# Kernel optimization log

Measured on AMD Instinct MI355X. Metric: run time of the kernel, lower is better.

Reference implementation:

```python
"""Hybrid streaming-encoder trunk: 4 layers, YOCO-style dual path.

Layers 0..N_A-1 (mixer A): macaron half SwiGLU -> [chunked gMLP spatial gating | 4-head memory
cross-attention] -> macaron half SwiGLU.
The stream after the last A layer (including its second half-FFN) is normalised once and projected
once into the shared stick-breaking K/V, used by every B layer.
Layers N_A..DEPTH-1 (mixer B): macaron half SwiGLU -> [stick-breaking attention over the shared
K/V | 4-head memory cross-attention] -> macaron half SwiGLU.
Each token-mixing sub-layer uses one combined input projection whose columns are split among its
head groups, and one output projection over the concatenated group outputs.
Final RMSNorm.

Inputs : x (BATCH, SEQ, D_MODEL) float32, mem (BATCH, N_MEM, D_MODEL) float32, plus weights.
Output : (BATCH, SEQ, D_MODEL).
"""
import jax, jax.numpy as jnp
from jax import lax
import numpy as np

D_MODEL = 1024
BATCH = 2
SEQ = 8192
DEPTH = 4

CHUNK = 64
N_A = DEPTH // 2
N_B = DEPTH - N_A
N_MEM = 256
MEM_HEADS = 4
MEM_HEAD_DIM = D_MODEL // 16
MEM_W = MEM_HEADS * MEM_HEAD_DIM
GM_W = D_MODEL - MEM_W
GM_GROUPS = 6
GM_GC = GM_W // GM_GROUPS
GM_CHUNK = 128
SB_W = D_MODEL - MEM_W
SB_HEAD_DIM = 64
SB_HEADS = SB_W // SB_HEAD_DIM
SB_BLOCK = 128
D_FF = 2816
EPS = 1e-6


def rms_norm(x, g):
    xf = x.astype(jnp.float32)
    r = lax.rsqrt(jnp.mean(xf * xf, axis=-1, keepdims=True) + EPS)
    return (xf * r).astype(x.dtype) * g


def half_swiglu(x, g, w_gate, w_up, w_down):
    h = rms_norm(x, g)
    return (jax.nn.silu(h @ w_gate) * (h @ w_up)) @ w_down


def memory_attention(q, mem_kv):
    b, s, _ = q.shape
    k, v = jnp.split(mem_kv, 2, axis=-1)
    q = q.reshape(b, s, MEM_HEADS, MEM_HEAD_DIM)
    k = k.reshape(b, N_MEM, MEM_HEADS, MEM_HEAD_DIM)
    v = v.reshape(b, N_MEM, MEM_HEADS, MEM_HEAD_DIM)
    scores = jnp.einsum('bshd,bmhd->bhsm', q, k).astype(jnp.float32) * (MEM_HEAD_DIM ** -0.5)
    p = jax.nn.softmax(scores, axis=-1).astype(v.dtype)
    return jnp.einsum('bhsm,bmhd->bshd', p, v).reshape(b, s, MEM_W)


def gmlp_chunk_mask():
    pos = np.arange(GM_CHUNK)
    return jnp.asarray((pos[None, :] // CHUNK) <= (pos[:, None] // CHUNK))


def gmlp_spatial_gating(u, v, v_gain, w_s, b_s):
    b, s, _ = u.shape
    v = rms_norm(v, v_gain)
    vb = v.reshape(b, s // GM_CHUNK, GM_CHUNK, GM_GROUPS, GM_GC)
    w = jnp.where(gmlp_chunk_mask()[None], w_s, 0.0).astype(v.dtype)
    mixed = jnp.einsum('gts,bnsgc->bntgc', w, vb) + b_s.T[None, None, :, :, None]
    return u * mixed.reshape(b, s, GM_W)


def stick_breaking_attention(q, k, v):
    b, s, h, d = q.shape
    nblk = s // SB_BLOCK
    qb = q.reshape(b, nblk, SB_BLOCK, h, d).transpose(1, 0, 2, 3, 4)
    starts = jnp.arange(nblk, dtype=jnp.int32) * SB_BLOCK
    key_pos = jnp.arange(s, dtype=jnp.int32)
    scale = d ** -0.5

    def block(args):
        qi, start = args
        z = jnp.einsum('bqhd,bkhd->bhqk', qi, k).astype(jnp.float32) * scale
        qpos = start + jnp.arange(SB_BLOCK, dtype=jnp.int32)
        causal = key_pos[None, :] < qpos[:, None]
        log_beta = jax.nn.log_sigmoid(z)
        log_one_minus = jnp.where(causal, jax.nn.log_sigmoid(-z), 0.0)
        suffix = lax.cumsum(log_one_minus, axis=3, reverse=True) - log_one_minus
        a = jnp.where(causal, jnp.exp(log_beta + suffix), 0.0).astype(v.dtype)
        return jnp.einsum('bhqk,bkhd->bqhd', a, v)

    out = lax.map(block, (qb, starts))
    return out.transpose(1, 0, 2, 3, 4).reshape(b, s, h * d)


def setup_inputs(seed: int = 0) -> dict:
    key = jax.random.key(seed)
    ks = iter(jax.random.split(key, 32))
    f32 = jnp.float32

    def w(shape, fan_in):
        return jax.random.normal(next(ks), shape, f32) * (fan_in ** -0.5)

    def gain(shape):
        return 1.0 + 0.02 * jax.random.normal(next(ks), shape, f32)

    return {
        "x": jax.random.normal(next(ks), (BATCH, SEQ, D_MODEL), f32),
        "mem": jax.random.normal(next(ks), (BATCH, N_MEM, D_MODEL), f32),
        "ffn1_norm": gain((DEPTH, D_MODEL)),
        "ffn1_w_gate": w((DEPTH, D_MODEL, D_FF), D_MODEL),
        "ffn1_w_up": w((DEPTH, D_MODEL, D_FF), D_MODEL),
        "ffn1_w_down": w((DEPTH, D_FF, D_MODEL), D_FF),
        "mix_norm": gain((DEPTH, D_MODEL)),
        "ffn2_norm": gain((DEPTH, D_MODEL)),
        "ffn2_w_gate": w((DEPTH, D_MODEL, D_FF), D_MODEL),
        "ffn2_w_up": w((DEPTH, D_MODEL, D_FF), D_MODEL),
        "ffn2_w_down": w((DEPTH, D_FF, D_MODEL), D_FF),
        "mem_norm": gain((D_MODEL,)),
        "w_mem_kv": w((DEPTH, D_MODEL, 2 * MEM_W), D_MODEL),
        "a_w_in": w((N_A, D_MODEL, 2 * GM_W + MEM_W), D_MODEL),
        "a_v_norm": gain((N_A, GM_W)),
        "a_w_spatial": w((N_A, GM_GROUPS, GM_CHUNK, GM_CHUNK), GM_CHUNK),
        "a_b_spatial": gain((N_A, GM_GROUPS, GM_CHUNK)),
        "a_w_out": w((N_A, GM_W + MEM_W, D_MODEL), GM_W + MEM_W),
        "kv_norm": gain((D_MODEL,)),
        "w_kv": w((D_MODEL, 2 * SB_W), D_MODEL),
        "b_w_in": w((N_B, D_MODEL, SB_W + MEM_W), D_MODEL),
        "b_w_out": w((N_B, SB_W + MEM_W, D_MODEL), SB_W + MEM_W),
        "final_norm": gain((D_MODEL,)),
    }


def reference(x, mem, ffn1_norm, ffn1_w_gate, ffn1_w_up, ffn1_w_down, mix_norm,
              ffn2_norm, ffn2_w_gate, ffn2_w_up, ffn2_w_down, mem_norm, w_mem_kv,
              a_w_in, a_v_norm, a_w_spatial, a_b_spatial, a_w_out,
              kv_norm, w_kv, b_w_in, b_w_out, final_norm):
    b, s, _ = x.shape
    mem_h = rms_norm(mem, mem_norm)
    shared_k = shared_v = None
    for l in range(DEPTH):
        if l == N_A:
            kv = rms_norm(x, kv_norm) @ w_kv
            shared_k, shared_v = jnp.split(kv, 2, axis=-1)
            shared_k = shared_k.reshape(b, s, SB_HEADS, SB_HEAD_DIM)
            shared_v = shared_v.reshape(b, s, SB_HEADS, SB_HEAD_DIM)

        x = x + 0.5 * half_swiglu(x, ffn1_norm[l], ffn1_w_gate[l], ffn1_w_up[l], ffn1_w_down[l])

        h = rms_norm(x, mix_norm[l])
        mem_kv = mem_h @ w_mem_kv[l]
        if l < N_A:
            i = l
            proj = h @ a_w_in[i]
            uv = jax.nn.gelu(proj[..., :2 * GM_W])
            u, v = uv[..., :GM_W], uv[..., GM_W:]
            q_mem = proj[..., 2 * GM_W:]
            y_tok = gmlp_spatial_gating(u, v, a_v_norm[i], a_w_spatial[i], a_b_spatial[i])
            y = jnp.concatenate([y_tok, memory_attention(q_mem, mem_kv)], axis=-1)
            x = x + y @ a_w_out[i]
        else:
            j = l - N_A
            proj = h @ b_w_in[j]
            q_sb = proj[..., :SB_W].reshape(b, s, SB_HEADS, SB_HEAD_DIM)
            q_mem = proj[..., SB_W:]
            y_tok = stick_breaking_attention(q_sb, shared_k, shared_v)
            y = jnp.concatenate([y_tok, memory_attention(q_mem, mem_kv)], axis=-1)
            x = x + y @ b_w_out[j]

        x = x + 0.5 * half_swiglu(x, ffn2_norm[l], ffn2_w_gate[l], ffn2_w_up[l], ffn2_w_down[l])
    return rms_norm(x, final_norm)
```

## Files before the change

### kernel.hip

```cpp
#include <hip/hip_runtime.h>
#include <hip/hip_cooperative_groups.h>
#include <cstdio>
#include <cstdint>
namespace cg = cooperative_groups;
__device__ __forceinline__ int lane_id_opaque() { int l = __builtin_amdgcn_mbcnt_hi(~0u, __builtin_amdgcn_mbcnt_lo(~0u, 0u)); asm volatile("" : "+v"(l)); return l; }
namespace pg8 {
#define PG8_LAS __attribute__((address_space(3)))
typedef unsigned short bf16_t;
typedef short bf16x8 __attribute__((ext_vector_type(8)));
typedef float f32x4 __attribute__((ext_vector_type(4)));
typedef unsigned u32x4 __attribute__((ext_vector_type(4)));
constexpr int BM = 256, BK = 64, HALF = 128, HTB = HALF * BK * 2  , STAGE_BYTES = 8 * HTB, NXCD = 8, WGM = 8;

__host__ __device__ __forceinline__ int lds_byte(int r, int c) { const int st = (r >> 4) * 2 + (c >> 5), rr = r & 15, cc = c & 31, ob = rr * 64 + cc * 2; return st * 1024 + (ob ^ (((ob >> 9) & 1) << 5)); }
__host__ __device__ __forceinline__ void stage_rc(int b, int& R, int& C) { const int st = b / 1024, sb = b % 1024, swz = sb ^ (((sb >> 9) & 1) << 5); R = (st >> 1) * 16 + swz / 64; C = (st & 1) * 32 + (swz % 64) / 2; }
__host__ __device__ __forceinline__ int perm32(int rho) { const int n = rho >> 4, i = rho & 15; return 8 * (i >> 2) + 4 * n + (i & 3); }

struct Unit { int pm, pn, ord; };
struct Gemm { const bf16_t* A; const bf16_t* Bt; int M, N, K; };

struct StaticOrder {
    int nM, nN, nwg, G, c;
    __host__ __device__ void init(int M, int N, int G_, int c_) { nM = M / BM; nN = N / BM; nwg = nM * nN; G = G_; c = c_; }
    __host__ __device__ bool next(int i, Unit& u) const {
// ... 293 lines not shown
                const int row = row0 + ai * 128 + m * 16, b = row >> 13, s = row & 8191;
                const float rr = rtab[u.ord * 256 + (row & 255)];
                float ss = 0.f;
#pragma unroll
                for (int bj = 0; bj < 2; ++bj) {
                    float v[8];
#pragma unroll
                    for (int n = 0; n < 2; ++n)
#pragma unroll
                        for (int j = 0; j < 4; ++j) v[4 * n + j] = acc[ai][bj][m][n][j] * rr;
                    if (u.pn < 6) {
#pragma unroll
                        for (int e = 0; e < 8; ++e) v[e] = gelu_tanh_f(v[e]);
                    }
                    if (u.pn < 3) {
                        u32x4 w; w.x = pk2(v[0], v[1]); w.y = pk2(v[2], v[3]); w.z = pk2(v[4], v[5]); w.w = pk2(v[6], v[7]);
                        *(u32x4*)(U + (size_t)row * 768 + u.pn * 256 + bj * 128 + cw) = w;
                    } else if (u.pn < 6) {
                        const int cv = (u.pn - 3) * 256 + bj * 128 + cw;
                        bf16_t* vp = VTA + (((size_t)b * (SEQ / 128) + (s >> 7)) * 768 + cv) * 128 + (s & 127);
#pragma unroll
                        for (int e = 0; e < 8; e += 2) { ss += v[e] * v[e] + v[e + 1] * v[e + 1]; const unsigned p = pk2(v[e], v[e + 1]); vp[e * 128] = (bf16_t)(p & 0xffffu); vp[(e + 1) * 128] = (bf16_t)(p >> 16); }
                    } else {
                        u32x4 w; w.x = pk2(v[0], v[1]); w.y = pk2(v[2], v[3]); w.z = pk2(v[4], v[5]); w.w = pk2(v[6], v[7]);
                        *(u32x4*)(QM + (size_t)row * 256 + bj * 128 + cw) = w;
                    }
                }
                if (u.pn >= 3 && u.pn < 6) { ss += __shfl_xor(ss, 16); ss += __shfl_xor(ss, 32); if (fq == 0) sq_add(vsq + row, ss); }
            }
    }
};
struct EpiProjB {
    static constexpr bool PERM = true, AFTER_DRAIN = false;
    bf16_t* P; const LAS float* rtab;
    __device__ __forceinline__ void operator()(const f32x4 (&acc)[2][2][4][2], const Unit& u, int wr, int wc, int fr_in, int fq_in) const {
        int fr = fr_in, fq = fq_in; asm volatile("" : "+v"(fr), "+v"(fq));
        const int row0 = u.pm * 256 + wr * 64 + fr, col0 = u.pn * 256 + wc * 32 + 8 * fq;
#pragma unroll
        for (int ai = 0; ai < 2; ++ai)
#pragma unroll
            for (int m = 0; m < 4; ++m) {
                const int row = row0 + ai * 128 + m * 16;
                const float rr = rtab[u.ord * 256 + (row & 255)];
#pragma unroll
                for (int bj = 0; bj < 2; ++bj) {
                    const f32x4 v0 = acc[ai][bj][m][0] * rr, v1 = acc[ai][bj][m][1] * rr;
                    u32x4 w; w.x = pk2(v0[0], v0[1]); w.y = pk2(v0[2], v0[3]); w.z = pk2(v1[0], v1[1]); w.w = pk2(v1[2], v1[3]);
                    *(u32x4*)(P + (size_t)row * DM + col0 + bj * 128) = w;
                }
            }
    }
};
struct EpiMemKV {
    static constexpr bool PERM = true, AFTER_DRAIN = false;
    bf16_t* KM; bf16_t* VMT; const sq_t* memsq;
    __device__ __forceinline__ void operator()(const f32x4 (&acc)[2][2][4][2], const Unit& u, int wr, int wc, int fr_in, int fq_in) const {
        int fr = fr_in, fq = fq_in; asm volatile("" : "+v"(fr), "+v"(fq));
        const int row0 = u.pm * 256 + wr * 64 + fr;
#pragma unroll
        for (int ai = 0; ai < 2; ++ai)
#pragma unroll
            for (int m = 0; m < 4; ++m) {
                const int row = row0 + ai * 128 + m * 16, b = row >> 8, key = row & 255;
                const float rr = __builtin_amdgcn_rsqf(sq_read(memsq + row) * (1.f / 1024.f) + EPS);
#pragma unroll
                for (int bj = 0; bj < 2; ++bj) {
                    const int c = u.pn * 256 + bj * 128 + wc * 32 + 8 * fq, l = c >> 9, cc = c & 511;
                    float v[8];
#pragma unroll
                    for (int n = 0; n < 2; ++n)
#pragma unroll
                        for (int j = 0; j < 4; ++j) v[4 * n + j] = acc[ai][bj][m][n][j] * rr;
                    if (cc < 256) {
                        const int head = cc >> 6, d = cc & 63;
                        u32x4 w; w.x = pk2(v[0], v[1]); w.y = pk2(v[2], v[3]); w.z = pk2(v[4], v[5]); w.w = pk2(v[6], v[7]);
                        *(u32x4*)(KM + ((size_t)((l * 2 + b) * 4 + head) * 256 + key) * 64 + d) = w;
                    } else {
                        const int cv = cc - 256, head = cv >> 6, d = cv & 63;
                        bf16_t* vp = VMT + (((size_t)((l * 2 + b) * 4 + head) * 4 + (key >> 6)) * 64 + d) * 64 + (key & 63);
#pragma unroll
                        for (int e = 0; e < 8; e += 2) { const unsigned p = pk2(v[e], v[e + 1]); vp[e * 64] = (bf16_t)(p & 0xffffu); vp[(e + 1) * 64] = (bf16_t)(p >> 16); }
                    }
                }
            }
    }
};


__device__ __forceinline__ void tile_load(const bf16_t* __restrict__ g, size_t gstride, u32x4 (&r)[8], int lane) {
    const bf16_t* p = g + (size_t)(lane >> 3) * gstride + 8 * (lane & 7);
#pragma unroll
    for (int i = 0; i < 8; ++i) r[i] = *(const u32x4*)(p + (size_t)(8 * i) * gstride);
}
__device__ __forceinline__ void tile_store(LAS unsigned char* t, const u32x4 (&r)[8], int lane) {
#pragma unroll
    for (int i = 0; i < 8; ++i) { const int row = 8 * i + (lane >> 3); *(LAS u32x4*)(t + row * 128 + ((((lane & 7) ^ (row >> 1)) & 7) << 4)) = r[i]; }
}
__device__ __forceinline__ bf16x8 tile_frag(const LAS unsigned char* t, int row, int chunk) { return *(const LAS bf16x8*)(t + row * 128 + (((chunk ^ (row >> 1)) & 7) << 4)); }

__device__ __forceinline__ void qtile_to_frags(const bf16_t* __restrict__ g  , size_t pitch, LAS unsigned char* img  , bf16x8 (&qf)[4], int lane) {
    u32x4 r[4];
    const bf16_t* p = g + (size_t)(lane >> 3) * pitch + 8 * (lane & 7);
#pragma unroll
    for (int i = 0; i < 4; ++i) r[i] = *(const u32x4*)(p + (size_t)(8 * i) * pitch);
#pragma unroll
    for (int i = 0; i < 4; ++i) { const int row = 8 * i + (lane >> 3); *(LAS u32x4*)(img + row * 128 + ((((lane & 7) ^ (row >> 1)) & 7) << 4)) = r[i]; }
#pragma unroll
    for (int ks = 0; ks < 4; ++ks) qf[ks] = tile_frag(img, lane & 31, 2 * ks + (lane >> 5));
}
__device__ __forceinline__ void otile_store(const f32x16& o0, const f32x16& o1, float scale, LAS unsigned char* img  , bf16_t* __restrict__ g  , int lane) {
    const int q = lane & 31, h = lane >> 5;
#pragma unroll
    for (int g4 = 0; g4 < 4; ++g4) {
        u32x2 w0, w1;
        w0.x = pk2(o0[4 * g4] * scale, o0[4 * g4 + 1] * scale); w0.y = pk2(o0[4 * g4 + 2] * scale, o0[4 * g4 + 3] * scale);
        w1.x = pk2(o1[4 * g4] * scale, o1[4 * g4 + 1] * scale); w1.y = pk2(o1[4 * g4 + 2] * scale, o1[4 * g4 + 3] * scale);
        *(LAS u32x2*)(img + q * 128 + (((g4 ^ (q >> 1)) & 7) << 4) + 8 * h) = w0;
        *(LAS u32x2*)(img + q * 128 + ((((4 + g4) ^ (q >> 1)) & 7) << 4) + 8 * h) = w1;
    }
#pragma unroll
    for (int i = 0; i < 4; ++i) { const int row = 8 * i + (lane >> 3), c = lane & 7; const u32x4 v = *(const LAS u32x4*)(img + row * 128 + (((c ^ (row >> 1)) & 7) << 4)); *(u32x4*)(g + (size_t)row * DM + 8 * c) = v; }
}

__device__ __forceinline__ void sb_attn_wave(const bf16_t* __restrict__ P, const bf16_t* __restrict__ Kb, const bf16_t* __restrict__ VTb, bf16_t* __restrict__ Y, int b, int hd, int qb, int lane, LAS unsigned char* tl  ) {
    const int q = lane & 31, h = lane >> 5;
    const int kap = 16 * ((q >> 2) & 1) + (q & 3) + 4 * (q >> 3);
    const int qpos = qb * 32 + q;
    bf16x8 qf[4];
    const bf16_t* Kh = Kb + (size_t)(b * NH + hd) * SEQ * 64;
    const bf16_t* Vh = VTb + (size_t)(b * NH + hd) * 64 * SEQ;
    LAS unsigned char* Kt = tl; LAS unsigned char* Vt = tl + 8192;
    u32x4 rk[8], rv[8];
    { const int kf = ((qb * 32 + 31) >> 6) * 64; tile_load(Kh + (size_t)kf * 64, 64, rk, lane); tile_load(Vh + (size_t)kf * 64, 64, rv, lane); }
    qtile_to_frags(P + (size_t)(b * SEQ + qb * 32) * DM + hd * 64, DM, Vt, qf, lane);
    f32x16 o0, o1;
#pragma unroll
    for (int i = 0; i < 16; ++i) { o0[i] = 0.f; o1[i] = 0.f; }
    float carry = 1.f;
    const float c1 = 0.125f * 1.4426950408889634f;
    for (int kt = (qb * 32 + 31) >> 6; kt >= 0; --kt) {
        const int k0 = kt * 64;
        tile_store(Kt, rk, lane); tile_store(Vt, rv, lane);
        if (kt > 0) { tile_load(Kh + (size_t)(k0 - 64) * 64, 64, rk, lane); tile_load(Vh + (size_t)(k0 - 64) * 64, 64, rv, lane); }
        f32x16 s0, s1;
#pragma unroll
        for (int i = 0; i < 16; ++i) { s0[i] = 0.f; s1[i] = 0.f; }
#pragma unroll
        for (int ks = 0; ks < 4; ++ks) {
            const bf16x8 a0 = tile_frag(Kt, kap, 2 * ks + h), a1 = tile_frag(Kt, 32 + kap, 2 * ks + h);
            s0 = MFMA32(a0, qf[ks], s0); s1 = MFMA32(a1, qf[ks], s1);
        }
        const int kb0 = k0 + 16 * h, kb1 = kb0 + 32;
        float T0 = 1.f, T1 = 1.f;
        if (k0 + 64 <= qb * 32) {
#pragma unroll
            for (int r = 0; r < 16; ++r) {
                { const float t = ex2(-fmaxf(s0[r] * c1, -60.f)); const float be = rcpf_(1.f + t); s0[r] = be; T0 *= t * be; }
                { const float t = ex2(-fmaxf(s1[r] * c1, -60.f)); const float be = rcpf_(1.f + t); s1[r] = be; T1 *= t * be; }
            }
        } else {
#pragma unroll
            for (int r = 0; r < 16; ++r) {
                { const float z = s0[r] * c1; const float t = ex2(-fabsf(z)); const float rc = rcpf_(1.f + t), tr = t * rc; const bool cz = (kb0 + r < qpos); s0[r] = cz ? (z >= 0.f ? rc : tr) : 0.f; T0 *= cz ? (z >= 0.f ? tr : rc) : 1.f; }
                { const float z = s1[r] * c1; const float t = ex2(-fabsf(z)); const float rc = rcpf_(1.f + t), tr = t * rc; const bool cz = (kb1 + r < qpos); s1[r] = cz ? (z >= 0.f ? rc : tr) : 0.f; T1 *= cz ? (z >= 0.f ? tr : rc) : 1.f; }
            }
        }
        const float To0 = __shfl_xor(T0, 32), To1 = __shfl_xor(T1, 32);
        const float off1 = h ? 1.f : To1;
        const float off0 = h ? (To1 * T1) : (To0 * (T1 * To1));
        float run = carry * off1;
#pragma unroll
        for (int r = 15; r >= 0; --r) { const float be = s1[r]; s1[r] = be * run; run *= (1.f - be); }
        run = carry * off0;
#pragma unroll
        for (int r = 15; r >= 0; --r) { const float be = s0[r]; s0[r] = be * run; run *= (1.f - be); }
        carry *= (T0 * T1) * (To0 * To1);
#pragma unroll
        for (int s2 = 0; s2 < 2; ++s2) {
            u32x4 p0, p1;
            p0.x = pk2(s0[8 * s2 + 0], s0[8 * s2 + 1]); p0.y = pk2(s0[8 * s2 + 2], s0[8 * s2 + 3]); p0.z = pk2(s0[8 * s2 + 4], s0[8 * s2 + 5]); p0.w = pk2(s0[8 * s2 + 6], s0[8 * s2 + 7]);
            p1.x = pk2(s1[8 * s2 + 0], s1[8 * s2 + 1]); p1.y = pk2(s1[8 * s2 + 2], s1[8 * s2 + 3]); p1.z = pk2(s1[8 * s2 + 4], s1[8 * s2 + 5]); p1.w = pk2(s1[8 * s2 + 6], s1[8 * s2 + 7]);
            const bf16x8 pf0 = __builtin_bit_cast(bf16x8, p0), pf1 = __builtin_bit_cast(bf16x8, p1);
            const bf16x8 va00 = tile_frag(Vt, q, 2 * h + s2), va01 = tile_frag(Vt, 32 + q, 2 * h + s2);
            const bf16x8 va10 = tile_frag(Vt, q, 4 + 2 * h + s2), va11 = tile_frag(Vt, 32 + q, 4 + 2 * h + s2);
            o0 = MFMA32(va00, pf0, o0); o1 = MFMA32(va01, pf0, o1);
            o0 = MFMA32(va10, pf1, o0); o1 = MFMA32(va11, pf1, o1);
        }
        if (__all(carry < 1e-37f)) break;
    }
    otile_store(o0, o1, 1.f, Kt, Y + (size_t)(b * SEQ + qb * 32) * DM + hd * 64, lane);
}

__device__ __forceinline__ void mem_attn_wave(const bf16_t* __restrict__ Qrow  , int qpitch, const bf16_t* __restrict__ Km  , const bf16_t* __restrict__ Vm  ,
                                              bf16_t* __restrict__ Yrow  , int lane, LAS unsigned char* tl  ) {
    const int q = lane & 31, h = lane >> 5;
    const int kap = 16 * ((q >> 2) & 1) + (q & 3) + 4 * (q >> 3);
    bf16x8 qf[4];
    LAS unsigned char* Kt = tl; LAS unsigned char* Vt = tl + 8192;
    u32x4 rk[8], rv[8];
    tile_load(Km, 64, rk, lane); tile_load(Vm, 64, rv, lane);
    qtile_to_frags(Qrow, (size_t)qpitch, Vt, qf, lane);
    f32x16 o0, o1;
#pragma unroll
    for (int i = 0; i < 16; ++i) { o0[i] = 0.f; o1[i] = 0.f; }
    const float c1 = 0.125f * 1.4426950408889634f;
    float mrun = -3.0e38f, sum = 0.f;
#pragma unroll 1
    for (int t = 0; t < 4; ++t) {
        tile_store(Kt, rk, lane); tile_store(Vt, rv, lane);
        if (t < 3) { tile_load(Km + (size_t)(t + 1) * 64 * 64, 64, rk, lane); tile_load(Vm + (size_t)(t + 1) * 64 * 64, 64, rv, lane); }
        f32x16 s0, s1;
#pragma unroll
        for (int i = 0; i < 16; ++i) { s0[i] = 0.f; s1[i] = 0.f; }
#pragma unroll
        for (int ks = 0; ks < 4; ++ks) { s0 = MFMA32(tile_frag(Kt, kap, 2 * ks + h), qf[ks], s0); s1 = MFMA32(tile_frag(Kt, 32 + kap, 2 * ks + h), qf[ks], s1); }
        float mt = -3.0e38f;
#pragma unroll
        for (int i = 0; i < 16; ++i) mt = fmaxf(mt, fmaxf(s0[i], s1[i]));
        mt = fmaxf(mt, __shfl_xor(mt, 32));
        const float mnew = fmaxf(mrun, mt), alpha = ex2((mrun - mnew) * c1), mb = mnew * c1;
        mrun = mnew; sum *= alpha;
#pragma unroll
        for (int i = 0; i < 16; ++i) { const float p0 = ex2(s0[i] * c1 - mb), p1 = ex2(s1[i] * c1 - mb); s0[i] = p0; s1[i] = p1; sum += p0 + p1; o0[i] *= alpha; o1[i] *= alpha; }
#pragma unroll
        for (int s2 = 0; s2 < 2; ++s2) {
            u32x4 p0, p1;
            p0.x = pk2(s0[8 * s2 + 0], s0[8 * s2 + 1]); p0.y = pk2(s0[8 * s2 + 2], s0[8 * s2 + 3]); p0.z = pk2(s0[8 * s2 + 4], s0[8 * s2 + 5]); p0.w = pk2(s0[8 * s2 + 6], s0[8 * s2 + 7]);
            p1.x = pk2(s1[8 * s2 + 0], s1[8 * s2 + 1]); p1.y = pk2(s1[8 * s2 + 2], s1[8 * s2 + 3]); p1.z = pk2(s1[8 * s2 + 4], s1[8 * s2 + 5]); p1.w = pk2(s1[8 * s2 + 6], s1[8 * s2 + 7]);
            const bf16x8 pf0 = __builtin_bit_cast(bf16x8, p0), pf1 = __builtin_bit_cast(bf16x8, p1);
            o0 = MFMA32(tile_frag(Vt, q, 2 * h + s2), pf0, o0); o1 = MFMA32(tile_frag(Vt, 32 + q, 2 * h + s2), pf0, o1);
            o0 = MFMA32(tile_frag(Vt, q, 4 + 2 * h + s2), pf1, o0); o1 = MFMA32(tile_frag(Vt, 32 + q, 4 + 2 * h + s2), pf1, o1);
        }
    }
    sum += __shfl_xor(sum, 32);
    otile_store(o0, o1, 1.f / sum, Kt, Yrow, lane);
}

__device__ __forceinline__ void gmlp_wave(const float* __restrict__ Wg  , const float* __restrict__ bias  , const float* __restrict__ gain  ,
                                          const bf16_t* __restrict__ VT  , const sq_t* __restrict__ vsq  , const bf16_t* __restrict__ Ur  ,
                                          bf16_t* __restrict__ Yr  , int tblk, int lane, LAS float* rvs  , LAS unsigned char* tl  ) {
    const int q = lane & 31, h = lane >> 5;
    f32x16 X[4];
#pragma unroll
    for (int cb = 0; cb < 4; ++cb)
#pragma unroll
        for (int i = 0; i < 16; ++i) X[cb][i] = 0.f;
    const int nsh = tblk < 2 ? 1 : 2;
    u32x4 rk[8];
    tile_load(VT, 128, rk, lane);
    {
        f32x2v r; r.x = __builtin_amdgcn_rsqf(sq_read(vsq + 2 * lane) * (1.f / 768.f) + EPS); r.y = __builtin_amdgcn_rsqf(sq_read(vsq + 2 * lane + 1) * (1.f / 768.f) + EPS);
        *(LAS f32x2v*)(rvs + 2 * lane) = r; asm volatile("s_waitcnt lgkmcnt(0)" ::: "memory");
    }
    const float* wld = Wg + (32 * tblk + (lane >> 4)) * 128 + 4 * (lane & 15);
    f32x4 rw[8];
#pragma unroll
    for (int i = 0; i < 8; ++i) rw[i] = *(const f32x4*)(wld + (4 * i) * 128);
#pragma unroll 1
    for (int sh = 0; sh < nsh; ++sh) {
        bf16x8 af[4];
        {
            LAS unsigned char* wimg = tl + 8192;
#pragma unroll
            for (int i = 0; i < 8; ++i) { const int tl_ = 4 * i + (lane >> 4), rho = 2 * tl_ + ((lane >> 3) & 1); *(LAS f32x4*)(wimg + rho * 128 + ((((lane & 7) ^ tl_) & 7) << 4)) = rw[i]; }
            if (sh + 1 < nsh) {
#pragma unroll
                for (int i = 0; i < 8; ++i) rw[i] = *(const f32x4*)(wld + (4 * i) * 128 + 64 * (sh + 1));
            }
        }
#pragma unroll
        for (int k4 = 0; k4 < 4; ++k4) {
            const int ks = 4 * sh + k4;
            const LAS unsigned char* wr_ = tl + 8192 + (2 * q + (k4 >> 1)) * 128; const int c16 = 4 * (k4 & 1) + 2 * h;
            const f32x4 w0 = *(const LAS f32x4*)(wr_ + (((c16 ^ q) & 7) << 4)), w1 = *(const LAS f32x4*)(wr_ + ((((c16 + 1) ^ q) & 7) << 4));
            const f32x4 q0 = *(const LAS f32x4*)(rvs + 16 * ks + 8 * h), q1 = *(const LAS f32x4*)(rvs + 16 * ks + 8 * h + 4);
            u32x4 ap; ap.x = pk2(w0[0] * q0[0], w0[1] * q0[1]); ap.y = pk2(w0[2] * q0[2], w0[3] * q0[3]); ap.z = pk2(w1[0] * q1[0], w1[1] * q1[1]); ap.w = pk2(w1[2] * q1[2], w1[3] * q1[3]);
            af[k4] = __builtin_bit_cast(bf16x8, ap);
        }
#pragma unroll
        for (int ch = 0; ch < 2; ++ch) {
            LAS unsigned char* img = tl + ch * 8192;
            tile_store(img, rk, lane);
            if (ch == 0) tile_load(VT + 64 * 128 + 64 * sh, 128, rk, lane);
            else if (sh + 1 < nsh) tile_load(VT + 64 * (sh + 1), 128, rk, lane);
#pragma unroll
            for (int k4 = 0; k4 < 4; ++k4)
#pragma unroll
                for (int c2 = 0; c2 < 2; ++c2) X[2 * ch + c2] = MFMA32(af[k4], tile_frag(img, 32 * c2 + q, 2 * k4 + h), X[2 * ch + c2]);
        }
    }
    LAS float* mt = (LAS float*)tl;
    f32x4 bv[4];
#pragma unroll
    for (int g4 = 0; g4 < 4; ++g4) bv[g4] = *(const f32x4*)(bias + 32 * tblk + 8 * g4 + 4 * h);
#pragma unroll
    for (int cb = 0; cb < 4; ++cb) {
        const float gn = gain[32 * cb + q];
#pragma unroll
        for (int i = 0; i < 16; ++i) mt[((i & 3) + 8 * (i >> 2) + 4 * h) * 128 + 32 * cb + q] = gn * X[cb][i] + bv[i >> 2][i & 3];
    }
#pragma unroll
    for (int i8 = 0; i8 < 8; ++i8) {
        const int t = 4 * i8 + (lane >> 4), c8 = 8 * (lane & 15);
        const u32x4 uu = *(const u32x4*)(Ur + (size_t)(32 * tblk + t) * 768 + c8);
        const f32x4 m0 = *(const LAS f32x4*)(mt + t * 128 + c8), m1 = *(const LAS f32x4*)(mt + t * 128 + c8 + 4);
        u32x4 o;
        o.x = pk2(__uint_as_float(uu.x << 16) * m0[0], __uint_as_float(uu.x & 0xffff0000u) * m0[1]); o.y = pk2(__uint_as_float(uu.y << 16) * m0[2], __uint_as_float(uu.y & 0xffff0000u) * m0[3]);
        o.z = pk2(__uint_as_float(uu.z << 16) * m1[0], __uint_as_float(uu.z & 0xffff0000u) * m1[1]); o.w = pk2(__uint_as_float(uu.w << 16) * m1[2], __uint_as_float(uu.w & 0xffff0000u) * m1[3]);
        *(u32x4*)(Yr + (size_t)(32 * tblk + t) * DM + c8) = o;
    }
}

#define LDS_WAIT() asm volatile("s_waitcnt lgkmcnt(0)" ::: "memory")
struct WItem { const float* src; const float* g; bf16_t* dst; int N, K, k0, n0, drow0; bool valid; };
__device__ __forceinline__ WItem witem_decode(const cparams_t p, int it) {
    constexpr int IT_G = 16 * 88, IT_MEM = 16 * 16, IT_IN = 16 * 56, IT_OUT = 16 * 32, IT_LAYER = 6 * IT_G + IT_MEM + IT_IN + IT_OUT;
    bf16_t* Wb = (bf16_t*)(p->ws + WS_W);
    WItem w; w.g = nullptr; w.K = 1024; w.valid = true;
// ... 49 lines not shown
constexpr int WI_G = 16 * 88, WI_MEM = 16 * 16, WI_LAYER = 6 * WI_G + WI_MEM + 16 * 56 + 16 * 32, WI_KV = 16 * 48;
constexpr int WI_UPFRONT = WI_LAYER + 3 * WI_MEM, WI_DEFERRED = 3 * WI_LAYER + WI_KV, WI_SLICE = (WI_DEFERRED + 4) / 5;
__device__ __forceinline__ int wi_map(bool deferred, int i, bool& skip) {
    skip = false;
    if (!deferred) { if (i < WI_LAYER) return i; const int m = i - WI_LAYER; return (1 + m / WI_MEM) * WI_LAYER + 6 * WI_G + (m % WI_MEM); }
    int it;
    if (i < 2 * WI_LAYER) it = WI_LAYER + i; else if (i < 2 * WI_LAYER + WI_KV) return 4 * WI_LAYER + (i - 2 * WI_LAYER); else it = 3 * WI_LAYER + (i - 2 * WI_LAYER - WI_KV);
    const int r = it % WI_LAYER; skip = (r >= 6 * WI_G && r < 6 * WI_G + WI_MEM);
    return it;
}
__device__ __forceinline__ void convert_items(const cparams_t p, LAS float* scr, bool deferred, int lo, int hi, int w, int NW, int lane) {
    int i = lo + w; if (i >= hi) return;
    bool sk; WItem cur = witem_decode(p, wi_map(deferred, i, sk)); cur.valid = cur.valid && !sk; f32x4 v[8]; float gs[8];
    if (cur.valid) witem_load(cur, v, gs, lane);
    for (;;) {
        const int in_ = i + NW; const bool has = in_ < hi;
        WItem nx = cur; f32x4 v2[8]; float gs2[8];
        if (has) { bool sk2; nx = witem_decode(p, wi_map(deferred, in_, sk2)); nx.valid = nx.valid && !sk2; if (nx.valid) witem_load(nx, v2, gs2, lane); }
        if (cur.valid) witem_store(cur, v, gs, scr, lane);
        if (!has) break;
        cur = nx; i = in_;
#pragma unroll
        for (int k = 0; k < 8; ++k) { v[k] = v2[k]; gs[k] = gs2[k]; }
    }
}
__device__ __forceinline__ void prologue(const cparams_t p, LAS unsigned char* lds, int gw, int NGW, int wave, int lane) {
    LAS float* scr = (LAS float*)(lds + wave * 16384);
    convert_items(p, scr, false, 0, WI_UPFRONT, gw, NGW, lane);
    sq_t* rs0 = (sq_t*)(p->ws + WS_CTL + CTL_ROWSQ);
    bf16_t* XB = (bf16_t*)(p->ws + WS_XB);
    for (int m = gw; m < MROWS; m += 2 * NGW) {
        const bool two = (m + NGW) < MROWS; const int m2 = two ? m + NGW : m;
        const f32x4* xr = (const f32x4*)(p->x + (size_t)m * DM) + lane; u32x2* brow = (u32x2*)(XB + (size_t)m * DM) + lane;
        const f32x4* xr2 = (const f32x4*)(p->x + (size_t)m2 * DM) + lane; u32x2* brow2 = (u32x2*)(XB + (size_t)m2 * DM) + lane;
        f32x4 va[4], vb[4];
#pragma unroll
        for (int j = 0; j < 4; ++j) { va[j] = xr[64 * j]; vb[j] = xr2[64 * j]; }
        float ss = 0.f, ss2 = 0.f;
#pragma unroll
        for (int j = 0; j < 4; ++j) {
            u32x2 w; w.x = pk2(va[j][0], va[j][1]); w.y = pk2(va[j][2], va[j][3]); brow[64 * j] = w; ss += (va[j][0] * va[j][0] + va[j][1] * va[j][1]) + (va[j][2] * va[j][2] + va[j][3] * va[j][3]);
            u32x2 w2; w2.x = pk2(vb[j][0], vb[j][1]); w2.y = pk2(vb[j][2], vb[j][3]); if (two) brow2[64 * j] = w2; ss2 += (vb[j][0] * vb[j][0] + vb[j][1] * vb[j][1]) + (vb[j][2] * vb[j][2] + vb[j][3] * vb[j][3]);
        }
        ss = wave_sum(ss); ss2 = wave_sum(ss2);
        if (lane == 0) { rs0[m] = sq_fix(ss); if (two) rs0[m2] = sq_fix(ss2); }
    }
    sq_t* msq = (sq_t*)(p->ws + WS_CTL + CTL_MEMSQ);
    bf16_t* MB = (bf16_t*)(p->ws + WS_MEMB);
    for (int m = gw; m < BATCH * NMEM; m += NGW) {
        const f32x4* xr = (const f32x4*)(p->mem + (size_t)m * DM) + lane; u32x2* brow = (u32x2*)(MB + (size_t)m * DM) + lane;
        float ss = 0.f;
#pragma unroll
        for (int j = 0; j < 4; ++j) { const f32x4 v = xr[64 * j]; u32x2 w; w.x = pk2(v[0], v[1]); w.y = pk2(v[2], v[3]); brow[64 * j] = w; ss += (v[0] * v[0] + v[1] * v[1]) + (v[2] * v[2] + v[3] * v[3]); }
        ss = wave_sum(ss);
        if (lane == 0) msq[m] = sq_fix(ss);
    }
}

#define XB_TMO      128
#define XB_XCNT(j)  (256  + 64 * (j))
#define XB_XSUB(j)  (1280 + 64 * (j))
#define XB_XGEN(j)  (2304 + 64 * (j))
#define XB_TOP      3328
#define XB_TOPGEN   3392
#define XCD_BAR_WORDS 3456
#define XB_SPIN_CAP (1u << 18)

__device__ __forceinline__ unsigned xb_ld(unsigned* p)              { return __hip_atomic_load(p, __ATOMIC_RELAXED, __HIP_MEMORY_SCOPE_AGENT); }
__device__ __forceinline__ unsigned xb_add(unsigned* p, unsigned v) { return __hip_atomic_fetch_add(p, v, __ATOMIC_RELAXED, __HIP_MEMORY_SCOPE_AGENT); }
__device__ __forceinline__ unsigned xb_xcc_id() { return (unsigned)__builtin_amdgcn_s_getreg((3 << 11) | 20) & 0xFu; }
#define XB_SPIN(cond, bar) do { unsigned _sp = 0; while (cond) { __builtin_amdgcn_s_sleep(1); \
    if ((++_sp & 255u) == 0u) { if (xb_ld(&(bar)[XB_TMO])) break; if (_sp > XB_SPIN_CAP) { atomicAdd(&(bar)[XB_TMO], 1u); break; } } } } while (0)

struct XcdBarrier {
    unsigned* bar; unsigned x;
    volatile LAS unsigned* st;
};

__device__ __forceinline__ XcdBarrier xcd_barrier_post(unsigned* bar, volatile LAS unsigned* st) {
    XcdBarrier b; b.bar = bar; b.x = xb_xcc_id(); b.st = st;
    if (threadIdx.x == 0) (void)xb_add(&bar[XB_XCNT(b.x)], 1u);
    return b;
}
__device__ __forceinline__ void xcd_barrier_complete(unsigned* bar, unsigned x, unsigned& nloc, unsigned& nx) {
    const unsigned G = gridDim.x * gridDim.y * gridDim.z;
    unsigned sum, cnt, mine, sp = 0u;
    for (;;) {
        sum = 0u; cnt = 0u; mine = 0u;
#pragma unroll
        for (unsigned j = 0; j < 16; ++j) { const unsigned c = xb_ld(&bar[XB_XCNT(j)]); sum += c; cnt += (c > 0u) ? 1u : 0u; mine = (j == x) ? c : mine; }
        if (sum == G) break;
        __builtin_amdgcn_s_sleep(1);
        if ((++sp & 255u) == 0u) { if (xb_ld(&bar[XB_TMO])) break; if (sp > XB_SPIN_CAP) { atomicAdd(&bar[XB_TMO], 1u); break; } }
    }
    nloc = mine > 0u ? mine : 1u; nx = cnt > 0u ? cnt : 1u;
}

__device__ __forceinline__ void xcd_barrier(const XcdBarrier& b) {
    asm volatile("s_waitcnt vmcnt(0)" ::: "memory");
    __syncthreads();
    if (threadIdx.x == 0) {
        unsigned* bar = b.bar;
        __builtin_amdgcn_s_waitcnt(0);
        unsigned nloc = b.st[0], nx = b.st[1];
        if (nloc == 0u) { xcd_barrier_complete(bar, b.x, nloc, nx); b.st[0] = nloc; b.st[1] = nx; }
        const unsigned old = xb_add(&bar[XB_XSUB(b.x)], 1u);
        const unsigned gen = old / nloc;
        if (old + 1u == (gen + 1u) * nloc) {
            __builtin_amdgcn_fence(__ATOMIC_RELEASE, "agent");
            asm volatile("s_waitcnt vmcnt(0)" ::: "memory");
            const unsigned og = xb_add(&bar[XB_TOP], 1u);
            const unsigned tg = og / nx;
            if (og + 1u == (tg + 1u) * nx) xb_add(&bar[XB_TOPGEN], 1u);
            else XB_SPIN(xb_ld(&bar[XB_TOPGEN]) == tg, bar);
            __builtin_amdgcn_fence(__ATOMIC_ACQUIRE, "agent");
            xb_add(&bar[XB_XGEN(b.x)], 1u);
            asm volatile("s_waitcnt vmcnt(0)" ::: "memory");
        } else {
            XB_SPIN(xb_ld(&bar[XB_XGEN(b.x)]) == gen, bar);
            __builtin_amdgcn_fence(__ATOMIC_ACQUIRE, "agent");
            asm volatile("s_waitcnt vmcnt(0)" ::: "memory");
        }
    }
    __syncthreads();
}
struct MemOrder {
    int G, c;
    __device__ bool next(int i, Unit& u) const { const int L = i * G + c; if (L >= 16) return false; u.pm = L & 1; u.pn = L >> 1; u.ord = i; return true; }
    __device__ __forceinline__ void a_ready(const Unit&) const {}
    __device__ __forceinline__ void done(const Unit&) const {}
};
constexpr int RTAB_OFF = 136192;
template <class Sched> __device__ __forceinline__ void fill_rtab(LAS unsigned char* lds, const Sched& S, const sq_t* rowsq, int wave_id) {
    const int tid = wave_id * 64 + lane_id_opaque();
    LAS float* rt = (LAS float*)(lds + RTAB_OFF);
#pragma unroll 1
    for (int i = 0; i < 8; ++i) {
        Unit u; if (!S.next(i, u)) break;
        if ((tid >> 8) == (i & 1)) rt[i * 256 + (tid & 255)] = __builtin_amdgcn_rsqf(sq_read(rowsq + u.pm * 256 + (tid & 255)) * (1.f / 1024.f) + EPS);
    }
    __syncthreads();
}
#define GRID_SYNC() _Pragma("unroll 1") for (int rs_ = 0; rs_ < REP_SYNC; ++rs_) xcd_barrier(xbar)
#define GRID_SYNC_CG() do { asm volatile("s_waitcnt vmcnt(0) lgkmcnt(0)" ::: "memory"); __syncthreads(); grid.sync(); __builtin_amdgcn_fence(__ATOMIC_ACQUIRE, "agent"); asm volatile("s_waitcnt vmcnt(0)" ::: "memory"); __syncthreads(); } while (0)
__global__ void __launch_bounds__(NWAVES * 64, 2) yoco_fwd(Params p_args_in_kernarg_segment) {
    extern __shared__ __attribute__((aligned(16))) unsigned char lds_raw[];
    LAS unsigned char* lds = (LAS unsigned char*)lds_raw;
    cg::grid_group grid = cg::this_grid();
    const int wave = __builtin_amdgcn_readfirstlane((int)threadIdx.x >> 6);
    const int G = gridDim.x, bx = blockIdx.x;
    const int gw = bx * NWAVES + wave, NGW = G * NWAVES;
    if (threadIdx.x < 16) ((LAS unsigned*)(lds + 131072))[threadIdx.x] = 0u;
    __syncthreads();
    const XcdBarrier xbar = xcd_barrier_post((unsigned*)(kparams()->ws + WS_CTL + CTL_BAR), (volatile LAS unsigned*)(lds + 131072));
    grid.sync();
#pragma unroll 1
    for (int rp = 0; rp < REP_PRO; ++rp) prologue(kparams(), lds, gw, NGW, wave, lane_id_opaque());
    GRID_SYNC();

#pragma unroll 1
    for (int ph = 0; ph < 28; ++ph) {
        const int l = ph / 7, t = ph % 7;
        const int lane = lane_id_opaque();
        const cparams_t p = kparams(); unsigned char* ws = p->ws;
        sq_t* rowsq = (sq_t*)(ws + WS_CTL + CTL_ROWSQ);
        sq_t* vsqb = (sq_t*)(ws + WS_CTL + CTL_VSQ);
        const sq_t* memsq = (const sq_t*)(ws + WS_CTL + CTL_MEMSQ);
        bf16_t* Wb = (bf16_t*)(ws + WS_W);
        bf16_t* XB = (bf16_t*)(ws + WS_XB);
        bf16_t* Hb = (bf16_t*)(ws + WS_H);
        bf16_t* Ub = (bf16_t*)(ws + WS_U); bf16_t* VTA = (bf16_t*)(ws + WS_VTA); bf16_t* QM = (bf16_t*)(ws + WS_QM); bf16_t* Pb = (bf16_t*)(ws + WS_P); bf16_t* Yb = (bf16_t*)(ws + WS_Y);
        bf16_t* Kb = (bf16_t*)(ws + WS_K); bf16_t* VTb = (bf16_t*)(ws + WS_VT);
        bf16_t* MB = (bf16_t*)(ws + WS_MEMB); bf16_t* KM = (bf16_t*)(ws + WS_KMEM); bf16_t* VMT = (bf16_t*)(ws + WS_VMEMT);
        bf16_t* Wl = Wb + (size_t)l * L_STRIDE;
        if (t == 0 || t == 5) {
            const bool kv = (t == 0 && l == 2);
            const int N = kv ? 7168 : 5632;
            const int slice = kv ? -1 : (l == 0 ? (t == 0 ? 0 : 1) : l == 1 ? (t == 0 ? 2 : 3) : (l == 2 ? 4 : -1));
            const int GG = (slice >= 0 && G >= 64) ? G - 16 : G;
            if (bx >= GG) {
                convert_items(p, (LAS float*)(lds + wave * 16384), true, slice * WI_SLICE, (slice + 1) * WI_SLICE < WI_DEFERRED ? (slice + 1) * WI_SLICE : WI_DEFERRED, (bx - GG) * NWAVES + wave, 16 * NWAVES, lane);
            } else {
                pg8::Gemm g{XB, Wl + (t == 0 ? L_GU1 : L_GU2), MROWS, N, 1024}; pg8::StaticOrder S; S.init(MROWS, N, GG, bx);
                fill_rtab(lds, S, rowsq + (size_t)(3 * l + (t == 0 ? 0 : 2)) * MROWS, wave);
                EpiSwiGLU E{Hb, (const LAS float*)(lds + RTAB_OFF), Kb, VTb};
#pragma unroll 1
                for (int rp = 0; rp < REP_GU; ++rp) pg8::gemm_phase<EpiSwiGLU, pg8::StaticOrder, true, true>(lds, g, S, E, wave);
                if (ph == 0) {
                    pg8::Gemm gm{MB, (const bf16_t*)(ws + WS_WMEM), BATCH * NMEM, 2048, 1024}; MemOrder SM{GG, (bx + 16) % GG};
                    EpiMemKV EM{KM, VMT, memsq};
                    pg8::gemm_phase<EpiMemKV, MemOrder, true, true>(lds, gm, SM, EM, wave);
                }
            }
        } else if (t == 1 || t == 4 || t == 6) {
            const bool outp = (t == 4);
            pg8::Gemm g{outp ? Yb : Hb, Wl + (t == 1 ? L_D1 : (t == 4 ? L_OUT : L_D2)), MROWS, 1024, outp ? 1024 : FF}; pg8::StaticOrder S; S.init(MROWS, 1024, G, bx);
            EpiResid E{XB, rowsq + (size_t)(3 * l + (t == 1 ? 1 : (t == 4 ? 2 : 3))) * MROWS, outp ? 1.0f : 0.5f};
            pg8::gemm_phase<EpiResid, pg8::StaticOrder, true, true>(lds, g, S, E, wave);
        } else if (t == 2) {
            const sq_t* rs = rowsq + (size_t)(3 * l + 1) * MROWS;
            if (l < 2) {
                pg8::Gemm g{XB, Wl + L_IN, MROWS, 1792, 1024}; pg8::StaticOrder S; S.init(MROWS, 1792, G, bx);
                fill_rtab(lds, S, rs, wave);
                EpiProjA E{Ub, VTA, QM, (const LAS float*)(lds + RTAB_OFF), vsqb + (size_t)l * MROWS};
#pragma unroll 1
                for (int rp = 0; rp < REP_IN; ++rp) pg8::gemm_phase<EpiProjA, pg8::StaticOrder, true, true>(lds, g, S, E, wave);
            } else {
                pg8::Gemm g{XB, Wl + L_IN, MROWS, 1024, 1024}; pg8::StaticOrder S; S.init(MROWS, 1024, G, bx);
                fill_rtab(lds, S, rs, wave);
                EpiProjB E{Pb, (const LAS float*)(lds + RTAB_OFF)};
#pragma unroll 1
                for (int rp = 0; rp < REP_IN; ++rp) pg8::gemm_phase<EpiProjB, pg8::StaticOrder, true, true>(lds, g, S, E, wave);
            }
        } else {
#pragma unroll 1
          for (int rp = 0; rp < REP_MIX; ++rp) {
            if (l < 2) {
                constexpr int NU_G = 128 * 6 * 4, NU = NU_G + 2048;
                for (int u = gw; u < NU; u += NGW) {
                    const int lane = lane_id_opaque();
                    if (u < NU_G) {
                        const int w = u / 24, rem = u % 24, g = rem >> 2, tblk = rem & 3, b = w >> 6, s0 = (w & 63) * 128, row0 = b * SEQ + s0;
                        gmlp_wave(p->a_w_sp + (size_t)(l * 6 + g) * 16384, p->a_b_sp + (l * 6 + g) * 128, p->a_v_norm + l * 768 + g * 128,
                                  VTA + (((size_t)b * (SEQ / 128) + (w & 63)) * 768 + g * 128) * 128, vsqb + (size_t)l * MROWS + row0, Ub + (size_t)row0 * 768 + g * 128, Yb + (size_t)row0 * DM + g * 128, tblk, lane, (LAS float*)(lds + 132096 + wave * 512), lds + wave * 16384);
                    } else {
                        const int v = u - NU_G, qb = v & 255, head = (v >> 8) & 3, b = v >> 10, row0 = b * SEQ + qb * 32;
                        mem_attn_wave(QM + (size_t)row0 * 256 + head * 64, 256, KM + (size_t)((l * 2 + b) * 4 + head) * 256 * 64, VMT + (size_t)((l * 2 + b) * 4 + head) * 64 * 256,
                                      Yb + (size_t)row0 * DM + 768 + head * 64, lane, lds + wave * 16384);
                    }
                }
            } else {
                constexpr int NU_S = 2 * NH * 256, NU = NU_S + 2048;
                for (int u = gw; u < NU; u += NGW) {
                    const int lane = lane_id_opaque();
                    if (u < NU_S) {
                        const int qb = u & 255, bh = u >> 8, hd = bh % NH, b = bh / NH;
                        sb_attn_wave(Pb, Kb, VTb, Yb, b, hd, qb, lane, lds + wave * 16384);
                    } else {
                        const int v = u - NU_S, qb = v & 255, head = (v >> 8) & 3, b = v >> 10, row0 = b * SEQ + qb * 32;
                        mem_attn_wave(Pb + (size_t)row0 * DM + 768 + head * 64, DM, KM + (size_t)((l * 2 + b) * 4 + head) * 256 * 64, VMT + (size_t)((l * 2 + b) * 4 + head) * 64 * 256,
                                      Yb + (size_t)row0 * DM + 768 + head * 64, lane, lds + wave * 16384);
                    }
                }
            }
          }
        }
        GRID_SYNC();
    }
    {
        const cparams_t p = kparams(); const sq_t* rs = (const sq_t*)(p->ws + WS_CTL + CTL_ROWSQ) + (size_t)12 * MROWS; const int lane = lane_id_opaque();
        const f32x4* gr = (const f32x4*)p->final_norm + lane;
        f32x4 gv[4];
#pragma unroll
        for (int j = 0; j < 4; ++j) gv[j] = gr[64 * j];
        const bf16_t* XBf = (const bf16_t*)(p->ws + WS_XB);
        for (int m = gw; m < MROWS; m += 2 * NGW) {
            const bool two = (m + NGW) < MROWS; const int m2 = two ? m + NGW : m;
            const float r0 = __builtin_amdgcn_rsqf(sq_read(rs + m) * (1.f / 1024.f) + EPS), r1 = __builtin_amdgcn_rsqf(sq_read(rs + m2) * (1.f / 1024.f) + EPS);
            const u32x2* x0 = (const u32x2*)(XBf + (size_t)m * DM) + lane; const u32x2* x1 = (const u32x2*)(XBf + (size_t)m2 * DM) + lane;
            f32x4* o0 = (f32x4*)(p->out + (size_t)m * DM) + lane; f32x4* o1 = (f32x4*)(p->out + (size_t)m2 * DM) + lane;
            u32x2 a[4], b[4];
#pragma unroll
            for (int j = 0; j < 4; ++j) { a[j] = x0[64 * j]; b[j] = x1[64 * j]; }
#pragma unroll
            for (int j = 0; j < 4; ++j) {
                const f32x4 av = {__uint_as_float(a[j].x << 16), __uint_as_float(a[j].x & 0xffff0000u), __uint_as_float(a[j].y << 16), __uint_as_float(a[j].y & 0xffff0000u)};
                const f32x4 bv = {__uint_as_float(b[j].x << 16), __uint_as_float(b[j].x & 0xffff0000u), __uint_as_float(b[j].y << 16), __uint_as_float(b[j].y & 0xffff0000u)};
                o0[64 * j] = av * r0 * gv[j]; if (two) o1[64 * j] = bv * r1 * gv[j];
            }
        }
    }
}

extern "C" void kernel_launch(void* const* d_in, const int* in_sizes, int n_in, void* d_out, int out_size, void* d_ws, size_t ws_size, hipStream_t stream) {
    static int grid = 0;
    if (grid == 0) {
        if (n_in != 23 || in_sizes[0] != MROWS * DM || out_size != MROWS * DM || ws_size < WS_END) {
            fprintf(stderr, "kernel_launch: unexpected problem (n_in %d, in0 %d, out %d, ws %zu; need ws >= %zu)\n", n_in, n_in > 0 ? in_sizes[0] : -1, out_size, ws_size, (size_t)WS_END); grid = -1; return; }
        int dev = 0, cus = 0, per_cu = 0;
        (void)hipGetDevice(&dev); (void)hipDeviceGetAttribute(&cus, hipDeviceAttributeMultiprocessorCount, dev);
        if (hipFuncSetAttribute((const void*)yoco_fwd, hipFuncAttributeMaxDynamicSharedMemorySize, LDS_BYTES) != hipSuccess) { fprintf(stderr, "kernel_launch: hipFuncSetAttribute failed\n"); grid = -1; return; }
        if (hipOccupancyMaxActiveBlocksPerMultiprocessor(&per_cu, (const void*)yoco_fwd, NWAVES * 64, LDS_BYTES) != hipSuccess || per_cu < 1) { fprintf(stderr, "kernel_launch: occupancy query failed (%d)\n", per_cu); per_cu = 1; }
        (void)hipGetLastError();
        grid = cus * 1;
        if (grid <= 0) grid = 256;
    }
    if (grid < 0) return;
    (void)hipMemsetAsync((char*)d_ws + WS_CTL, 0, CTL_BYTES, stream);
    Params p{};
    const float** pp = (const float**)&p;
    for (int i = 0; i < 23; ++i) pp[i] = (const float*)d_in[i];
    p.out = (float*)d_out; p.ws = (unsigned char*)d_ws;
    void* args[] = {&p};
    hipError_t e = hipLaunchCooperativeKernel((const void*)yoco_fwd, dim3(grid), dim3(NWAVES * 64), args, LDS_BYTES, stream);
    if (e != hipSuccess) fprintf(stderr, "kernel_launch: cooperative launch failed: %s (grid %d)\n", hipGetErrorString(e), grid);
}
```

Baseline: 2.694 ms.

## Remap work-group ranks by XCD id and unify stick-breaking gate loop

Replaces blockIdx-based work assignment with a virtual rank built from the hardware XCD id and a per-XCD arrival counter, after checking that every XCD holds the same number of blocks. GEMM tile orders and mixer wave-unit assignment then use this rank, so neighbouring tiles land on the same XCD and share its L2. It also folds the separate fully-unmasked stick-breaking gate path into the general masked path, which simplifies code but adds masking and select work to interior key blocks. The remap falls back to blockIdx when the XCD distribution is uneven.

```diff
diff --git a/kernel.hip b/kernel.hip
--- a/kernel.hip
+++ b/kernel.hip
@@ -469,18 +469,10 @@
         }
         const int kb0 = k0 + 16 * h, kb1 = kb0 + 32;
         float T0 = 1.f, T1 = 1.f;
-        if (k0 + 64 <= qb * 32) {
-#pragma unroll
-            for (int r = 0; r < 16; ++r) {
-                { const float t = ex2(-fmaxf(s0[r] * c1, -60.f)); const float be = rcpf_(1.f + t); s0[r] = be; T0 *= t * be; }
-                { const float t = ex2(-fmaxf(s1[r] * c1, -60.f)); const float be = rcpf_(1.f + t); s1[r] = be; T1 *= t * be; }
-            }
-        } else {
-#pragma unroll
-            for (int r = 0; r < 16; ++r) {
-                { const float z = s0[r] * c1; const float t = ex2(-fabsf(z)); const float rc = rcpf_(1.f + t), tr = t * rc; const bool cz = (kb0 + r < qpos); s0[r] = cz ? (z >= 0.f ? rc : tr) : 0.f; T0 *= cz ? (z >= 0.f ? tr : rc) : 1.f; }
-                { const float z = s1[r] * c1; const float t = ex2(-fabsf(z)); const float rc = rcpf_(1.f + t), tr = t * rc; const bool cz = (kb1 + r < qpos); s1[r] = cz ? (z >= 0.f ? rc : tr) : 0.f; T1 *= cz ? (z >= 0.f ? tr : rc) : 1.f; }
-            }
+#pragma unroll
+        for (int r = 0; r < 16; ++r) {
+            { const float z = s0[r] * c1; const float t = ex2(-fabsf(z)); const float rc = rcpf_(1.f + t), tr = t * rc; const bool cz = (kb0 + r < qpos); s0[r] = cz ? (z >= 0.f ? rc : tr) : 0.f; T0 *= cz ? (z >= 0.f ? tr : rc) : 1.f; }
+            { const float z = s1[r] * c1; const float t = ex2(-fabsf(z)); const float rc = rcpf_(1.f + t), tr = t * rc; const bool cz = (kb1 + r < qpos); s1[r] = cz ? (z >= 0.f ? rc : tr) : 0.f; T1 *= cz ? (z >= 0.f ? tr : rc) : 1.f; }
         }
         const float To0 = __shfl_xor(T0, 32), To1 = __shfl_xor(T1, 32);
         const float off1 = h ? 1.f : To1;
@@ -836,11 +828,23 @@
     const int gw = bx * NWAVES + wave, NGW = G * NWAVES;
     if (threadIdx.x < 16) ((LAS unsigned*)(lds + 131072))[threadIdx.x] = 0u;
     __syncthreads();
-    const XcdBarrier xbar = xcd_barrier_post((unsigned*)(kparams()->ws + WS_CTL + CTL_BAR), (volatile LAS unsigned*)(lds + 131072));
+    XcdBarrier xbar; xbar.bar = (unsigned*)(kparams()->ws + WS_CTL + CTL_BAR); xbar.x = xb_xcc_id(); xbar.st = (volatile LAS unsigned*)(lds + 131072);
+    if (threadIdx.x == 0) xbar.st[4] = xb_add(&xbar.bar[XB_XCNT(xbar.x)], 1u);
     grid.sync();
 #pragma unroll 1
     for (int rp = 0; rp < REP_PRO; ++rp) prologue(kparams(), lds, gw, NGW, wave, lane_id_opaque());
     GRID_SYNC();
+    if (threadIdx.x == 0) {
+        unsigned ok = (G % 8 == 0) ? 1u : 0u;
+#pragma unroll 1
+        for (unsigned j = 0; j < 16; ++j) { const unsigned c = xb_ld(&xbar.bar[XB_XCNT(j)]); ok &= (j < 8 ? (c == (unsigned)(G / 8)) : (c == 0u)) ? 1u : 0u; }
+        xbar.st[5] = ok;
+    }
+    __syncthreads();
+    const bool realp = __builtin_amdgcn_readfirstlane((int)xbar.st[5]) != 0;
+    const int rank_ = __builtin_amdgcn_readfirstlane((int)xbar.st[4]);
+    const int cv = realp ? rank_ * 8 + (int)xbar.x : bx;
+    const int gwm = (realp ? (int)xbar.x * (G / 8) + rank_ : bx) * NWAVES + wave;
 
 #pragma unroll 1
     for (int ph = 0; ph < 28; ++ph) {
@@ -862,35 +866,35 @@
             const int N = kv ? 7168 : 5632;
             const int slice = kv ? -1 : (l == 0 ? (t == 0 ? 0 : 1) : l == 1 ? (t == 0 ? 2 : 3) : (l == 2 ? 4 : -1));
             const int GG = (slice >= 0 && G >= 64) ? G - 16 : G;
-            if (bx >= GG) {
-                convert_items(p, (LAS float*)(lds + wave * 16384), true, slice * WI_SLICE, (slice + 1) * WI_SLICE < WI_DEFERRED ? (slice + 1) * WI_SLICE : WI_DEFERRED, (bx - GG) * NWAVES + wave, 16 * NWAVES, lane);
+            if (cv >= GG) {
+                convert_items(p, (LAS float*)(lds + wave * 16384), true, slice * WI_SLICE, (slice + 1) * WI_SLICE < WI_DEFERRED ? (slice + 1) * WI_SLICE : WI_DEFERRED, (cv - GG) * NWAVES + wave, 16 * NWAVES, lane);
             } else {
-                pg8::Gemm g{XB, Wl + (t == 0 ? L_GU1 : L_GU2), MROWS, N, 1024}; pg8::StaticOrder S; S.init(MROWS, N, GG, bx);
+                pg8::Gemm g{XB, Wl + (t == 0 ? L_GU1 : L_GU2), MROWS, N, 1024}; pg8::StaticOrder S; S.init(MROWS, N, GG, cv);
                 fill_rtab(lds, S, rowsq + (size_t)(3 * l + (t == 0 ? 0 : 2)) * MROWS, wave);
                 EpiSwiGLU E{Hb, (const LAS float*)(lds + RTAB_OFF), Kb, VTb};
 #pragma unroll 1
                 for (int rp = 0; rp < REP_GU; ++rp) pg8::gemm_phase<EpiSwiGLU, pg8::StaticOrder, true, true>(lds, g, S, E, wave);
                 if (ph == 0) {
-                    pg8::Gemm gm{MB, (const bf16_t*)(ws + WS_WMEM), BATCH * NMEM, 2048, 1024}; MemOrder SM{GG, (bx + 16) % GG};
+                    pg8::Gemm gm{MB, (const bf16_t*)(ws + WS_WMEM), BATCH * NMEM, 2048, 1024}; MemOrder SM{GG, (cv + 16) % GG};
                     EpiMemKV EM{KM, VMT, memsq};
                     pg8::gemm_phase<EpiMemKV, MemOrder, true, true>(lds, gm, SM, EM, wave);
                 }
             }
         } else if (t == 1 || t == 4 || t == 6) {
             const bool outp = (t == 4);
-            pg8::Gemm g{outp ? Yb : Hb, Wl + (t == 1 ? L_D1 : (t == 4 ? L_OUT : L_D2)), MROWS, 1024, outp ? 1024 : FF}; pg8::StaticOrder S; S.init(MROWS, 1024, G, bx);
+            pg8::Gemm g{outp ? Yb : Hb, Wl + (t == 1 ? L_D1 : (t == 4 ? L_OUT : L_D2)), MROWS, 1024, outp ? 1024 : FF}; pg8::StaticOrder S; S.init(MROWS, 1024, G, cv);
             EpiResid E{XB, rowsq + (size_t)(3 * l + (t == 1 ? 1 : (t == 4 ? 2 : 3))) * MROWS, outp ? 1.0f : 0.5f};
             pg8::gemm_phase<EpiResid, pg8::StaticOrder, true, true>(lds, g, S, E, wave);
         } else if (t == 2) {
             const sq_t* rs = rowsq + (size_t)(3 * l + 1) * MROWS;
             if (l < 2) {
-                pg8::Gemm g{XB, Wl + L_IN, MROWS, 1792, 1024}; pg8::StaticOrder S; S.init(MROWS, 1792, G, bx);
+                pg8::Gemm g{XB, Wl + L_IN, MROWS, 1792, 1024}; pg8::StaticOrder S; S.init(MROWS, 1792, G, cv);
                 fill_rtab(lds, S, rs, wave);
                 EpiProjA E{Ub, VTA, QM, (const LAS float*)(lds + RTAB_OFF), vsqb + (size_t)l * MROWS};
 #pragma unroll 1
                 for (int rp = 0; rp < REP_IN; ++rp) pg8::gemm_phase<EpiProjA, pg8::StaticOrder, true, true>(lds, g, S, E, wave);
             } else {
-                pg8::Gemm g{XB, Wl + L_IN, MROWS, 1024, 1024}; pg8::StaticOrder S; S.init(MROWS, 1024, G, bx);
+                pg8::Gemm g{XB, Wl + L_IN, MROWS, 1024, 1024}; pg8::StaticOrder S; S.init(MROWS, 1024, G, cv);
                 fill_rtab(lds, S, rs, wave);
                 EpiProjB E{Pb, (const LAS float*)(lds + RTAB_OFF)};
 #pragma unroll 1
@@ -901,7 +905,7 @@
           for (int rp = 0; rp < REP_MIX; ++rp) {
             if (l < 2) {
                 constexpr int NU_G = 128 * 6 * 4, NU = NU_G + 2048;
-                for (int u = gw; u < NU; u += NGW) {
+                for (int u = gwm; u < NU; u += NGW) {
                     const int lane = lane_id_opaque();
                     if (u < NU_G) {
                         const int w = u / 24, rem = u % 24, g = rem >> 2, tblk = rem & 3, b = w >> 6, s0 = (w & 63) * 128, row0 = b * SEQ + s0;
@@ -915,7 +919,7 @@
                 }
             } else {
                 constexpr int NU_S = 2 * NH * 256, NU = NU_S + 2048;
-                for (int u = gw; u < NU; u += NGW) {
+                for (int u = gwm; u < NU; u += NGW) {
                     const int lane = lane_id_opaque();
                     if (u < NU_S) {
                         const int qb = u & 255, bh = u >> 8, hd = bh % NH, b = bh / NH;
```

Measured after the change: 2.667 ms, median of 2. No clear change (-1.0%).
